# Optimization experiments

Measured on AMD Instinct MI355X. Metric: run time of the kernel, lower is better.

Reference implementation:

```python
import jax, jax.numpy as jnp
from jax import lax
import numpy as np

D_MODEL = 2048
BATCH = 1
SEQ = 16384
DEPTH = 2

D_FF = 5632
NORM_EPS = 1e-6
NEG = -1e30

A_HEADS = 4
A_DQK = 128
A_DV = 256
A_WIDTH = A_HEADS * A_DV
A_CHUNK = 64

B_HEADS = 8
B_Q_LORA = 384
B_KV_LORA = 256
B_NOPE = 128
B_ROPE = 64
B_DV = 128
B_QBLOCK = 128
ROPE_BASE = 10000.0

C_WIDTH = 1024
C_BLOCKS = 8
C_BLOCK_DIM = C_WIDTH // C_BLOCKS
C_CONV = 4
C_POW = 8.0

N_BRANCH = 3
BR_WIDTH = 1024

IN_SPLITS = (A_HEADS * A_DQK, A_HEADS * A_DQK, A_WIDTH, A_HEADS, A_HEADS, A_WIDTH,
             B_Q_LORA, B_KV_LORA, B_ROPE,
             C_WIDTH,
             N_BRANCH * D_MODEL)
N_IN = sum(IN_SPLITS)


def rmsnorm(x, g):
    xf = x.astype(jnp.float32)
    y = xf * lax.rsqrt(jnp.mean(xf * xf, axis=-1, keepdims=True) + NORM_EPS)
    return (y * g.astype(jnp.float32)).astype(x.dtype)


def swiglu(x, w_gate, w_up, w_down):
    return (jax.nn.silu(x @ w_gate) * (x @ w_up)) @ w_down


def apply_rope(x, cos, sin):
    xf = x.astype(jnp.float32)
    x1, x2 = jnp.split(xf, 2, axis=-1)
    return jnp.concatenate([x1 * cos - x2 * sin, x1 * sin + x2 * cos], axis=-1).astype(x.dtype)


def _to_chunks(t):
    b, s, h = t.shape[:3]
    t = t.reshape((b, s // A_CHUNK, A_CHUNK, h) + t.shape[3:])
    perm = (1, 0, 3, 2) + tuple(range(4, t.ndim))
    return t.transpose(perm)


def mlstm_chunkwise(q, k, v, i_pre, f_pre):
    b, s, h, _ = q.shape
    qf = q.astype(jnp.float32) * (A_DQK ** -0.5)
    kf = k.astype(jnp.float32)
    vf = v.astype(jnp.float32)
    log_i = i_pre.astype(jnp.float32)
    log_f = jax.nn.log_sigmoid(f_pre.astype(jnp.float32))
    xs = (_to_chunks(qf), _to_chunks(kf), _to_chunks(vf), _to_chunks(log_i), _to_chunks(log_f))
    causal = jnp.tril(jnp.ones((A_CHUNK, A_CHUNK), dtype=bool))

    def step(carry, inp):
        c_prev, n_prev, m_prev = carry
        qc, kc, vc, ic, lfc = inp
        bcum = jnp.cumsum(lfc, axis=-1)
        b_tot = bcum[..., -1]
        d_intra = bcum[..., :, None] - bcum[..., None, :] + ic[..., None, :]
        d_intra = jnp.where(causal, d_intra, NEG)
        d_inter = bcum + m_prev[..., None]
        m_t = jnp.maximum(jnp.max(d_intra, axis=-1), d_inter)
        w_intra = jnp.exp(d_intra - m_t[..., None])
        w_inter = jnp.exp(d_inter - m_t)
        sc = jnp.einsum('bhtd,bhsd->bhts', qc, kc) * w_intra
        num = (jnp.einsum('bhts,bhsv->bhtv', sc, vc)
               + w_inter[..., None] * jnp.einsum('bhtd,bhdv->bhtv', qc, c_prev))
        den = jnp.sum(sc, axis=-1) + w_inter * jnp.einsum('bhtd,bhd->bht', qc, n_prev)
        h_out = num / jnp.maximum(jnp.abs(den), jnp.exp(-m_t))[..., None]
        d_state = b_tot[..., None] - bcum + ic
        m_new = jnp.maximum(b_tot + m_prev, jnp.max(d_state, axis=-1))
        w_state = jnp.exp(d_state - m_new[..., None])
        w_prev = jnp.exp(b_tot + m_prev - m_new)
        c_new = w_prev[..., None, None] * c_prev + jnp.einsum('bhs,bhsd,bhsv->bhdv', w_state, kc, vc)
        n_new = w_prev[..., None] * n_prev + jnp.einsum('bhs,bhsd->bhd', w_state, kc)
        return (c_new, n_new, m_new), h_out

    init = (jnp.zeros((b, h, A_DQK, A_DV), jnp.float32),
            jnp.zeros((b, h, A_DQK), jnp.float32),
            jnp.full((b, h), NEG, jnp.float32))
    _, hs = lax.scan(step, init, xs)
    return hs.transpose(1, 0, 3, 2, 4).reshape(b, s, h, A_DV)


def mla_attention(q, k, v):
    b, s, h, dk = q.shape
    nb = s // B_QBLOCK
    scale = (B_NOPE + B_ROPE) ** -0.5
    qb = q.reshape(b, nb, B_QBLOCK, h, dk).transpose(1, 0, 2, 3, 4)
    kpos = jnp.arange(s)

    def block(args):
        qblk, start = args
        sc = jnp.einsum('bqhd,bkhd->bhqk', qblk, k).astype(jnp.float32) * scale
        qpos = start + jnp.arange(B_QBLOCK)
        sc = jnp.where(kpos[None, :] <= qpos[:, None], sc, NEG)
        p = jax.nn.softmax(sc, axis=-1)
        return jnp.einsum('bhqk,bkhd->bqhd', p.astype(v.dtype), v)

    out = lax.map(block, (qb, jnp.arange(nb) * B_QBLOCK))
    return out.transpose(1, 0, 2, 3, 4).reshape(b, s, h * B_DV)


def causal_depthwise_conv(x, w, bias):
    y = lax.conv_general_dilated(x, w[:, None, :].astype(x.dtype), window_strides=(1,),
                                 padding=[(C_CONV - 1, 0)],
                                 dimension_numbers=('NWC', 'WIO', 'NWC'),
                                 feature_group_count=x.shape[-1])
    return y + bias


def rg_lru(x, w_a, b_a, w_x, b_x, lam):
    b, s, c = x.shape
    xb = x.reshape(b, s, C_BLOCKS, C_BLOCK_DIM)
    r = jax.nn.sigmoid(jnp.einsum('bsnd,nde->bsne', xb, w_a).reshape(b, s, c) + b_a).astype(jnp.float32)
    gi = jax.nn.sigmoid(jnp.einsum('bsnd,nde->bsne', xb, w_x).reshape(b, s, c) + b_x).astype(jnp.float32)
    log_a = -C_POW * r * jax.nn.softplus(-lam.astype(jnp.float32))
    a = jnp.exp(log_a)
    u = jnp.sqrt(-jnp.expm1(2.0 * log_a)) * (gi * x.astype(jnp.float32))

    def combine(left, right):
        a1, b1 = left
        a2, b2 = right
        return a1 * a2, a2 * b1 + b2

    _, h = lax.associative_scan(combine, (a, u), axis=1)
    return h.astype(x.dtype)


def hybrid_layer(x, cos, sin, ffn1_norm, ffn1_w_gate, ffn1_w_up, ffn1_w_down, mix_norm, w_in,
                 mlstm_gate_bias, mlstm_out_norm, mla_q_norm, mla_w_uq, mla_kv_norm, mla_w_ukv,
                 lru_conv_w, lru_conv_b, lru_w_a, lru_b_a, lru_w_x, lru_b_x, lru_lambda,
                 w_branch, w_out, ffn2_norm, ffn2_w_gate, ffn2_w_up, ffn2_w_down):
    b, s, _ = x.shape
    x = x + 0.5 * swiglu(rmsnorm(x, ffn1_norm), ffn1_w_gate, ffn1_w_up, ffn1_w_down)

    u = rmsnorm(x, mix_norm)
    proj = u @ w_in
    offsets = np.cumsum(IN_SPLITS)[:-1].tolist()
    (a_q, a_k, a_v, a_i, a_f, a_o, b_cq, b_ckv, b_kr, c_x, gates) = jnp.split(proj, offsets, axis=-1)

    h_a = mlstm_chunkwise(a_q.reshape(b, s, A_HEADS, A_DQK), a_k.reshape(b, s, A_HEADS, A_DQK),
                          a_v.reshape(b, s, A_HEADS, A_DV),
                          a_i + mlstm_gate_bias[:A_HEADS], a_f + mlstm_gate_bias[A_HEADS:])
    h_a = rmsnorm(h_a, mlstm_out_norm.reshape(A_HEADS, A_DV)).reshape(b, s, A_WIDTH)
    y_a = (jax.nn.sigmoid(a_o.astype(jnp.float32)) * h_a).astype(x.dtype)

    q = (rmsnorm(b_cq, mla_q_norm) @ mla_w_uq).reshape(b, s, B_HEADS, B_NOPE + B_ROPE)
    q_nope, q_rope = jnp.split(q, [B_NOPE], axis=-1)
    q_rope = apply_rope(q_rope, cos[None, :, None, :], sin[None, :, None, :])
    kv = (rmsnorm(b_ckv, mla_kv_norm) @ mla_w_ukv).reshape(b, s, B_HEADS, B_NOPE + B_DV)
    k_nope, v_b = jnp.split(kv, [B_NOPE], axis=-1)
    k_rope = apply_rope(b_kr, cos[None], sin[None])
    k_b = jnp.concatenate([k_nope, jnp.broadcast_to(k_rope[:, :, None, :], (b, s, B_HEADS, B_ROPE))], axis=-1)
    q_b = jnp.concatenate([q_nope, q_rope], axis=-1)
    y_b = mla_attention(q_b, k_b, v_b)

    xc = causal_depthwise_conv(c_x, lru_conv_w, lru_conv_b)
    y_c = rg_lru(xc, lru_w_a, lru_b_a, lru_w_x, lru_b_x, lru_lambda)

    branches = jnp.stack([y_a, y_b, y_c], axis=2)
    proj_b = jnp.einsum('bsjc,jcd->bsjd', branches, w_branch)
    g = jax.nn.sigmoid(gates.reshape(b, s, N_BRANCH, D_MODEL))
    z = jnp.sum(g * proj_b, axis=2)
    x = x + z @ w_out

    x = x + 0.5 * swiglu(rmsnorm(x, ffn2_norm), ffn2_w_gate, ffn2_w_up, ffn2_w_down)
    return x


def setup_inputs(seed: int = 0) -> dict:
    key = jax.random.key(seed)
    ks = jax.random.split(key, 32)
    f32 = jnp.float32
    L = DEPTH

    def nrm(k, shape, fan_in):
        return jax.random.normal(k, shape, f32) * (fan_in ** -0.5)

    def gain(k, shape):
        return 1.0 + 0.01 * jax.random.normal(k, shape, f32)

    f_bias = jnp.linspace(3.0, 6.0, A_HEADS, dtype=f32)[None, :] + 0.01 * jax.random.normal(ks[7], (L, A_HEADS), f32)
    i_bias = 0.1 * jax.random.normal(ks[8], (L, A_HEADS), f32)
    a8 = jax.random.uniform(ks[20], (L, C_WIDTH), f32, 0.9, 0.999)
    a_base = a8 ** (1.0 / C_POW)
    lam = jnp.log(a_base) - jnp.log1p(-a_base)
    return {
        "x": jax.random.normal(ks[0], (BATCH, SEQ, D_MODEL), f32),
        "ffn1_norm": gain(ks[1], (L, D_MODEL)),
        "ffn1_w_gate": nrm(ks[2], (L, D_MODEL, D_FF), D_MODEL),
        "ffn1_w_up": nrm(ks[3], (L, D_MODEL, D_FF), D_MODEL),
        "ffn1_w_down": nrm(ks[4], (L, D_FF, D_MODEL), D_FF),
        "mix_norm": gain(ks[5], (L, D_MODEL)),
        "w_in": nrm(ks[6], (L, D_MODEL, N_IN), D_MODEL),
        "mlstm_gate_bias": jnp.concatenate([i_bias, f_bias], axis=-1),
        "mlstm_out_norm": gain(ks[9], (L, A_WIDTH)),
        "mla_q_norm": gain(ks[10], (L, B_Q_LORA)),
        "mla_w_uq": nrm(ks[11], (L, B_Q_LORA, B_HEADS * (B_NOPE + B_ROPE)), B_Q_LORA),
        "mla_kv_norm": gain(ks[12], (L, B_KV_LORA)),
        "mla_w_ukv": nrm(ks[13], (L, B_KV_LORA, B_HEADS * (B_NOPE + B_DV)), B_KV_LORA),
        "lru_conv_w": nrm(ks[14], (L, C_CONV, C_WIDTH), C_CONV),
        "lru_conv_b": 0.01 * jax.random.normal(ks[15], (L, C_WIDTH), f32),
        "lru_w_a": nrm(ks[16], (L, C_BLOCKS, C_BLOCK_DIM, C_BLOCK_DIM), C_BLOCK_DIM),
        "lru_b_a": 0.01 * jax.random.normal(ks[17], (L, C_WIDTH), f32),
        "lru_w_x": nrm(ks[18], (L, C_BLOCKS, C_BLOCK_DIM, C_BLOCK_DIM), C_BLOCK_DIM),
        "lru_b_x": 0.01 * jax.random.normal(ks[19], (L, C_WIDTH), f32),
        "lru_lambda": lam,
        "w_branch": nrm(ks[21], (L, N_BRANCH, BR_WIDTH, D_MODEL), BR_WIDTH),
        "w_out": nrm(ks[22], (L, D_MODEL, D_MODEL), D_MODEL),
        "ffn2_norm": gain(ks[23], (L, D_MODEL)),
        "ffn2_w_gate": nrm(ks[24], (L, D_MODEL, D_FF), D_MODEL),
        "ffn2_w_up": nrm(ks[25], (L, D_MODEL, D_FF), D_MODEL),
        "ffn2_w_down": nrm(ks[26], (L, D_FF, D_MODEL), D_FF),
        "final_norm": gain(ks[27], (D_MODEL,)),
    }


def reference(x, ffn1_norm, ffn1_w_gate, ffn1_w_up, ffn1_w_down, mix_norm, w_in,
              mlstm_gate_bias, mlstm_out_norm, mla_q_norm, mla_w_uq, mla_kv_norm, mla_w_ukv,
              lru_conv_w, lru_conv_b, lru_w_a, lru_b_a, lru_w_x, lru_b_x, lru_lambda,
              w_branch, w_out, ffn2_norm, ffn2_w_gate, ffn2_w_up, ffn2_w_down, final_norm):
    s = x.shape[1]
    pos = jnp.arange(s, dtype=jnp.float32)
    inv_freq = jnp.power(ROPE_BASE, -jnp.arange(0, B_ROPE, 2, dtype=jnp.float32) / B_ROPE)
    ang = pos[:, None] * inv_freq[None, :]
    cos, sin = jnp.cos(ang), jnp.sin(ang)
    for l in range(DEPTH):
        x = hybrid_layer(x, cos, sin, ffn1_norm[l], ffn1_w_gate[l], ffn1_w_up[l], ffn1_w_down[l],
                         mix_norm[l], w_in[l], mlstm_gate_bias[l], mlstm_out_norm[l],
                         mla_q_norm[l], mla_w_uq[l], mla_kv_norm[l], mla_w_ukv[l],
                         lru_conv_w[l], lru_conv_b[l], lru_w_a[l], lru_b_a[l], lru_w_x[l], lru_b_x[l],
# ... rest of the reference not shown
```

## Files before the change

### kernel.hip

```cpp
#include <hip/hip_runtime.h>
#include <hip/hip_cooperative_groups.h>
#include <cstdio>
#include <cstdint>
namespace cg = cooperative_groups;

#define DI __device__ __forceinline__
#define LAS __attribute__((address_space(3)))
typedef unsigned short bf16_t;
typedef short bf16x8 __attribute__((ext_vector_type(8)));
typedef short s16x4 __attribute__((ext_vector_type(4)));
typedef float f32x2 __attribute__((ext_vector_type(2)));
typedef float f32x4 __attribute__((ext_vector_type(4)));
typedef float f32x16 __attribute__((ext_vector_type(16)));
typedef unsigned u32x2 __attribute__((ext_vector_type(2)));
typedef unsigned u32x4 __attribute__((ext_vector_type(4)));
typedef __bf16 bf16x2_t __attribute__((ext_vector_type(2)));

constexpr int S = 16384, DM = 2048, FF = 5632, NIN = 10952, NP = 11008;
constexpr float EPS = 1e-6f;
constexpr int PC_Q = 0, PC_K = 512, PC_V = 1024, PC_O = 2048, PC_CQ = 3072, PC_CKV = 3456, PC_KR = 3712, PC_CX = 3776, PC_G = 4800, PC_I = 10944, PC_F = 10948;
constexpr float MQS = 0.08838834764831845f;
constexpr float AQS = 0.07216878364870322f * 1.4426950408889634f;

constexpr size_t MiB = 1u << 20;
// ... 283 lines not shown
                    else { wl.z = pk2(la[0], la[1]); wl.w = pk2(la[2], la[3]); wu.z = pk2(uu[0], uu[1]); wu.w = pk2(uu[2], uu[3]); } }
                *(u32x4*)(LA + (size_t)row * NP + ch0) = wl;
                *(u32x4*)(XC + (size_t)row * 1024 + ch0) = wu;
                asm volatile("" ::: "memory"); }
        }
    }
};
struct EpiMerge {
    static constexpr bool PERM = true;
    bf16_t* Z; const bf16_t* G; int first;
    DI void operator()(const Acc& acc, const Unit& u, int wr, int wc, int fr, int fq) const {
        const int row0 = u.pm * BM + wr * 64 + fr, col0 = u.pn * BM + wc * 32 + 8 * fq;
#pragma unroll
        for (int ai = 0; ai < 2; ++ai) {
            u32x4 gw[4][2], zw[4][2];
#pragma unroll
            for (int m = 0; m < 4; ++m) { const int row = row0 + ai * HALF + m * 16;
#pragma unroll
                for (int bj = 0; bj < 2; ++bj) { const int c = col0 + bj * HALF; gw[m][bj] = *(const u32x4*)(G + (size_t)row * NP + c);
                    zw[m][bj] = first ? (u32x4){0u, 0u, 0u, 0u} : *(const u32x4*)(Z + (size_t)row * DM + c); } }
            __builtin_amdgcn_sched_barrier(0);
#pragma unroll
            for (int m = 0; m < 4; ++m) { const int row = row0 + ai * HALF + m * 16;
#pragma unroll
                for (int bj = 0; bj < 2; ++bj) { const int c = col0 + bj * HALF;
                    const u32x4 g4 = gw[m][bj], z4 = zw[m][bj];
                    const float gv[8] = {bflo(g4.x), bfhi(g4.x), bflo(g4.y), bfhi(g4.y), bflo(g4.z), bfhi(g4.z), bflo(g4.w), bfhi(g4.w)};
                    const float zv[8] = {bflo(z4.x), bfhi(z4.x), bflo(z4.y), bfhi(z4.y), bflo(z4.z), bfhi(z4.z), bflo(z4.w), bfhi(z4.w)};
                    float o[8];
#pragma unroll
                    for (int n = 0; n < 2; ++n)
#pragma unroll
                        for (int j = 0; j < 4; ++j) o[n * 4 + j] = zv[n * 4 + j] + sigmoidf_(gv[n * 4 + j]) * acc[ai][bj][m][n][j];
                    u32x4 w; w.x = pk2(o[0], o[1]); w.y = pk2(o[2], o[3]); w.z = pk2(o[4], o[5]); w.w = pk2(o[6], o[7]);
                    *(u32x4*)(Z + (size_t)row * DM + c) = w; } }
            __builtin_amdgcn_sched_barrier(0);
        }
    }
};
}

DI int map_row(int map, int n) {
    switch (map) {
        case 1: return ((n >> 7) << 8) + (n & 127);
        case 2: return ((n >> 7) << 8) + 128 + (n & 127);
        case 3: { if (n < 2048) return n; if (n < 2052) return PC_I + n - 2048; if (n < 2056) return PC_F + n - 2052; if (n < 3080) return PC_O + n - 2056; if (n < 3464) return PC_CQ + n - 3080;
                  if (n < 3720) return PC_CKV + n - 3464; if (n < 3784) return PC_KR + n - 3720; if (n < 4808) return PC_CX + n - 3784; return PC_G + n - 4808; }
        case 4: { const int hh = n / 192, dd = n - hh * 192; if (dd < 128) return n; const int jj = dd - 128; return hh * 192 + 128 + (jj < 32 ? 2 * jj : 2 * (jj - 32) + 1); }
        case 5: { const int hh = n >> 8, dd = n & 255; return dd < 128 ? hh * 128 + dd : 1024 + hh * 128 + dd - 128; }
        default: return n;
    }
}
DI void convert_mat(const float* W, int K, int N, bf16_t* WT, int map, int& rot) {
    const int tid_ = opaque_tid(), lane = tid_ & 63, gw = blockIdx.x * 8 + (tid_ >> 6), ngw = gridDim.x * 8, r = lane >> 3, c = lane & 7;
    const int nnb = (N + 31) >> 5, nkb = K >> 6, nitems = nnb * nkb;
    int it = gw - rot; if (it < 0) it += ngw;
    for (; it < nitems; it += 2 * ngw) {
        const int it2 = it + ngw; const bool two = it2 < nitems;
        const int nbA = it / nkb, kbA = it - nbA * nkb, nA = nbA * 32 + 4 * c, kA = kbA * 64 + 8 * r;
        const int nbB = two ? it2 / nkb : nbA, kbB = two ? it2 - nbB * nkb : kbA, nB = nbB * 32 + 4 * c, kB = kbB * 64 + 8 * r;
        const bool okA = nA < N, okB = two && nB < N;
        f32x4 va[8], vb[8];
        if (okA) { const float* src = W + (size_t)kA * N + nA;
#pragma unroll
            for (int i = 0; i < 8; ++i) va[i] = *(const f32x4*)(src + (size_t)i * N); }
        if (okB) { const float* src = W + (size_t)kB * N + nB;
#pragma unroll
            for (int i = 0; i < 8; ++i) vb[i] = *(const f32x4*)(src + (size_t)i * N); }
        __builtin_amdgcn_sched_barrier(0);
#define CV_STORE(v, n0, k0) do { u32x4 o; \
            o.x = pk2(v[0].x, v[1].x); o.y = pk2(v[2].x, v[3].x); o.z = pk2(v[4].x, v[5].x); o.w = pk2(v[6].x, v[7].x); *(u32x4*)(WT + (size_t)map_row(map, (n0)) * K + (k0)) = o; \
            o.x = pk2(v[0].y, v[1].y); o.y = pk2(v[2].y, v[3].y); o.z = pk2(v[4].y, v[5].y); o.w = pk2(v[6].y, v[7].y); *(u32x4*)(WT + (size_t)map_row(map, (n0) + 1) * K + (k0)) = o; \
            o.x = pk2(v[0].z, v[1].z); o.y = pk2(v[2].z, v[3].z); o.z = pk2(v[4].z, v[5].z); o.w = pk2(v[6].z, v[7].z); *(u32x4*)(WT + (size_t)map_row(map, (n0) + 2) * K + (k0)) = o; \
            o.x = pk2(v[0].w, v[1].w); o.y = pk2(v[2].w, v[3].w); o.z = pk2(v[4].w, v[5].w); o.w = pk2(v[6].w, v[7].w); *(u32x4*)(WT + (size_t)map_row(map, (n0) + 3) * K + (k0)) = o; } while (0)
        if (okA) CV_STORE(va, nA, kA);
        if (okB) CV_STORE(vb, nB, kB);
#undef CV_STORE
    }
    rot = (rot + nitems) % ngw;
}

DI void rmsnorm_rows(const float* X, const float* g, bf16_t* O) {
    const int tid_ = opaque_tid(), lane = tid_ & 63, gw = blockIdx.x * 8 + (tid_ >> 6), ngw = gridDim.x * 8;
    f32x4 gv[8];
#pragma unroll
    for (int j = 0; j < 8; ++j) gv[j] = ((const f32x4*)g)[lane + 64 * j];
    for (int r = gw; r < S; r += ngw) {
        const f32x4* xr = (const f32x4*)(X + (size_t)r * DM) + lane; f32x4 v[8]; float s = 0.f;
#pragma unroll
        for (int j = 0; j < 8; ++j) { v[j] = xr[64 * j]; s += (v[j].x * v[j].x + v[j].y * v[j].y) + (v[j].z * v[j].z + v[j].w * v[j].w); }
        const float rstd = 1.f / sqrtf(wave_sum(s) * (1.f / DM) + EPS);
        u32x2* o8 = (u32x2*)(O + (size_t)r * DM) + lane;
#pragma unroll
        for (int j = 0; j < 8; ++j) { u32x2 w; w.x = pk2(v[j].x * rstd * gv[j].x, v[j].y * rstd * gv[j].y); w.y = pk2(v[j].z * rstd * gv[j].z, v[j].w * rstd * gv[j].w); o8[64 * j] = w; }
    }
}
DI void final_norm_rows(float* X, const float* g) {
    const int tid_ = opaque_tid(), lane = tid_ & 63, gw = blockIdx.x * 8 + (tid_ >> 6), ngw = gridDim.x * 8;
    f32x4 gv[8];
#pragma unroll
    for (int j = 0; j < 8; ++j) gv[j] = ((const f32x4*)g)[lane + 64 * j];
    for (int r = gw; r < S; r += ngw) {
        f32x4* xr = (f32x4*)(X + (size_t)r * DM) + lane; f32x4 v[8]; float s = 0.f;
#pragma unroll
        for (int j = 0; j < 8; ++j) { v[j] = xr[64 * j]; s += (v[j].x * v[j].x + v[j].y * v[j].y) + (v[j].z * v[j].z + v[j].w * v[j].w); }
        const float rstd = 1.f / sqrtf(wave_sum(s) * (1.f / DM) + EPS);
#pragma unroll
        for (int j = 0; j < 8; ++j) xr[64 * j] = v[j] * rstd * gv[j];
    }
}
DI void prep_rows(bf16_t* P, const float* qn, const float* kvn, const float* cw, const float* cb, const f32x2* tab, bf16_t* XC) {
    const int tid_ = opaque_tid(), lane = tid_ & 63, gw = blockIdx.x * 8 + (tid_ >> 6), ngw = gridDim.x * 8;
    f32x2 qg[3], kg[2], cbv[8], cwv[8][4];
#pragma unroll
    for (int k = 0; k < 3; ++k) qg[k] = *(const f32x2*)(qn + 128 * k + 2 * lane);
#pragma unroll
    for (int k = 0; k < 2; ++k) kg[k] = *(const f32x2*)(kvn + 128 * k + 2 * lane);
#pragma unroll
    for (int k = 0; k < 8; ++k) { cbv[k] = *(const f32x2*)(cb + 128 * k + 2 * lane);
#pragma unroll
        for (int jj = 0; jj < 4; ++jj) cwv[k][jj] = *(const f32x2*)(cw + jj * 1024 + 128 * k + 2 * lane); }
    for (int t = gw; t < S; t += ngw) {
        bf16_t* row = P + (size_t)t * NP;
        unsigned wq[3], wk[2], wc[8][4];
#pragma unroll
        for (int k = 0; k < 3; ++k) wq[k] = *(const unsigned*)(row + PC_CQ + 128 * k + 2 * lane);
#pragma unroll
        for (int k = 0; k < 2; ++k) wk[k] = *(const unsigned*)(row + PC_CKV + 128 * k + 2 * lane);
        const int j = lane & 31; const float x1 = bf2f(row[PC_KR + j]), x2 = bf2f(row[PC_KR + 32 + j]); const f32x2 cs = tab[(size_t)t * 32 + j];
#pragma unroll
        for (int k = 0; k < 8; ++k)
#pragma unroll
            for (int jj = 0; jj < 4; ++jj) { const int tt = t - 3 + jj; wc[k][jj] = tt >= 0 ? *(const unsigned*)(P + (size_t)tt * NP + PC_CX + 128 * k + 2 * lane) : 0u; }
        __builtin_amdgcn_sched_barrier(0);
        { float s = 0.f;
#pragma unroll
          for (int k = 0; k < 3; ++k) { const float a = bflo(wq[k]), b = bfhi(wq[k]); s += a * a + b * b; }
          const float rstd = 1.f / sqrtf(wave_sum(s) * (1.f / 384.f) + EPS);
#pragma unroll
          for (int k = 0; k < 3; ++k) *(unsigned*)(row + PC_CQ + 128 * k + 2 * lane) = pk2(bflo(wq[k]) * rstd * qg[k].x, bfhi(wq[k]) * rstd * qg[k].y); }
        { float s = 0.f;
#pragma unroll
          for (int k = 0; k < 2; ++k) { const float a = bflo(wk[k]), b = bfhi(wk[k]); s += a * a + b * b; }
          const float rstd = 1.f / sqrtf(wave_sum(s) * (1.f / 256.f) + EPS);
#pragma unroll
          for (int k = 0; k < 2; ++k) *(unsigned*)(row + PC_CKV + 128 * k + 2 * lane) = pk2(bflo(wk[k]) * rstd * kg[k].x, bfhi(wk[k]) * rstd * kg[k].y); }
        { const unsigned o = pk2(x1 * cs.x - x2 * cs.y, x1 * cs.y + x2 * cs.x); if (lane < 32) *(unsigned*)(row + PC_KR + 2 * j) = o; }
#pragma unroll
        for (int k = 0; k < 8; ++k) { float a0 = cbv[k].x, a1 = cbv[k].y;
#pragma unroll
            for (int jj = 0; jj < 4; ++jj) { a0 += cwv[k][jj].x * bflo(wc[k][jj]); a1 += cwv[k][jj].y * bfhi(wc[k][jj]); }
            *(unsigned*)(XC + (size_t)t * 1024 + 128 * k + 2 * lane) = pk2(a0, a1); }
    }
}

DI void lru_p1(const bf16_t* LA, const bf16_t* U, float* CA, float* CH) {
    const int tid = opaque_tid();
    for (int c = blockIdx.x; c < 256; c += gridDim.x) {
        float h0 = 0.f, h1 = 0.f, s0 = 0.f, s1 = 0.f;
#pragma unroll 1
        for (int t0 = 0; t0 < 64; t0 += 16) {
            unsigned lw[16], uw[16];
#pragma unroll
            for (int i = 0; i < 16; ++i) { const size_t row = (size_t)c * 64 + t0 + i; lw[i] = *(const unsigned*)(LA + row * NP + 2 * tid); uw[i] = *(const unsigned*)(U + row * 1024 + 2 * tid); }
#pragma unroll
            for (int i = 0; i < 16; ++i) { const float l0 = bflo(lw[i]), l1 = bfhi(lw[i]); s0 += l0; s1 += l1; h0 = __expf(l0) * h0 + bflo(uw[i]); h1 = __expf(l1) * h1 + bfhi(uw[i]); }
        }
        CA[c * 1024 + 2 * tid] = __expf(s0); CA[c * 1024 + 2 * tid + 1] = __expf(s1); CH[c * 1024 + 2 * tid] = h0; CH[c * 1024 + 2 * tid + 1] = h1;
    }
}
DI void lru_p2(const float* CA, const float* CH, float* CARRY) {
    const int tid = opaque_tid(), lane = tid & 63, gw = blockIdx.x * 8 + (tid >> 6), ngw = gridDim.x * 8;
    for (int ch = gw; ch < 1024; ch += ngw) {
        float a[4], hh[4];
#pragma unroll
        for (int i = 0; i < 4; ++i) { a[i] = CA[(4 * lane + i) * 1024 + ch]; hh[i] = CH[(4 * lane + i) * 1024 + ch]; }
        float A = a[0], H = hh[0];
#pragma unroll
        for (int i = 1; i < 4; ++i) { H = a[i] * H + hh[i]; A = A * a[i]; }
#pragma unroll
        for (int o = 1; o < 64; o <<= 1) { const float Ap = __shfl_up(A, o), Hp = __shfl_up(H, o); if (lane >= o) { H = A * Hp + H; A = A * Ap; } }
        float st = __shfl_up(H, 1); if (lane == 0) st = 0.f;
#pragma unroll
        for (int i = 0; i < 4; ++i) { CARRY[(4 * lane + i) * 1024 + ch] = st; st = a[i] * st + hh[i]; }
    }
}
DI void lru_p3(const bf16_t* LA, const bf16_t* U, const float* CARRY, bf16_t* Y) {
    const int tid = opaque_tid();
    for (int c = blockIdx.x; c < 256; c += gridDim.x) {
        float h0 = CARRY[c * 1024 + 2 * tid], h1 = CARRY[c * 1024 + 2 * tid + 1];
#pragma unroll 1
        for (int t0 = 0; t0 < 64; t0 += 16) {
            unsigned lw[16], uw[16];
#pragma unroll
            for (int i = 0; i < 16; ++i) { const size_t row = (size_t)c * 64 + t0 + i; lw[i] = *(const unsigned*)(LA + row * NP + 2 * tid); uw[i] = *(const unsigned*)(U + row * 1024 + 2 * tid); }
            asm volatile("" ::: "memory");
#pragma unroll
            for (int i = 0; i < 16; ++i) { const size_t row = (size_t)c * 64 + t0 + i; h0 = __expf(bflo(lw[i])) * h0 + bflo(uw[i]); h1 = __expf(bfhi(lw[i])) * h1 + bfhi(uw[i]);
                *(unsigned*)(Y + row * 3072 + 2048 + 2 * tid) = pk2(h0, h1); }
            asm volatile("" ::: "memory");
        }
    }
}

DI void mlstm_a(LAS unsigned char* smem, const bf16_t* P, const float* gbias, bf16_t* CS, float* SMALL) {
    const int tid = opaque_tid(), lane = tid & 63, wid = tid >> 6, l31 = lane & 31, h = lane >> 5, q4 = (lane & 15) >> 2, p4 = lane & 3, blk = (lane >> 4) & 1;
    LAS float* sw = (LAS float*)smem;
    LAS unsigned char* Ks = smem + 1024;
    LAS unsigned char* Vs = smem + 1024 + 20480;
    for (int uid = blockIdx.x; uid < 1024; uid += gridDim.x) {
        const int c = uid >> 2, hh = uid & 3; const size_t row0 = (size_t)c * 64;
        if (wid == 0) {
            const bf16_t* r = P + (row0 + lane) * NP;
            const float li = bf2f(r[PC_I + hh]) + gbias[hh], lf = logsigmoid_(bf2f(r[PC_F + hh]) + gbias[4 + hh]);
            const float bc = wave_incl_scan(lf, lane), bt = __shfl(bc, 63), ds = bt - bc + li, M = wave_max(ds);
            sw[lane] = expf(ds - M);
            if (lane == 0) { SMALL[SM_BT + uid] = bt; SMALL[SM_MC + uid] = M; }
        }
        __syncthreads();
#pragma unroll
        for (int i = 0; i < 2; ++i) { const int id = tid + 512 * i, s = id >> 4, d8 = (id & 15) * 8; const u32x4 v = *(const u32x4*)(P + (row0 + s) * NP + PC_K + hh * 128 + d8); const float w = sw[s];
            u32x4 o; o.x = pk2(bflo(v.x) * w, bfhi(v.x) * w); o.y = pk2(bflo(v.y) * w, bfhi(v.y) * w); o.z = pk2(bflo(v.z) * w, bfhi(v.z) * w); o.w = pk2(bflo(v.w) * w, bfhi(v.w) * w);
            *(LAS u32x4*)(Ks + s * 320 + d8 * 2) = o; }
#pragma unroll
        for (int i = 0; i < 4; ++i) { const int id = tid + 512 * i, s = id >> 5, d8 = (id & 31) * 8; *(LAS u32x4*)(Vs + s * 576 + d8 * 2) = *(const u32x4*)(P + (row0 + s) * NP + PC_V + hh * 256 + d8); }
        __syncthreads();
        f32x16 acc[4];
#pragma unroll
        for (int d = 0; d < 4; ++d)
#pragma unroll
            for (int i = 0; i < 16; ++i) acc[d][i] = 0.f;
#pragma unroll
        for (int kk = 0; kk < 4; ++kk) {
            const bf16x8 vf = tr_frag(Vs + (16 * kk + 8 * h + q4) * 576 + (32 * wid + 16 * blk) * 2 + 8 * p4, 576);
#pragma unroll
            for (int d = 0; d < 4; ++d) { const bf16x8 kf = tr_frag(Ks + (16 * kk + 8 * h + q4) * 320 + (32 * d + 16 * blk) * 2 + 8 * p4, 320); acc[d] = mfma32(kf, vf, acc[d]); }
        }
        bf16_t* cs = CS + (size_t)uid * 32768 + (32 * wid + l31) * 128;
#pragma unroll
        for (int d = 0; d < 4; ++d)
#pragma unroll
            for (int g = 0; g < 4; ++g) { u32x2 w; w.x = pk2(acc[d][4 * g], acc[d][4 * g + 1]); w.y = pk2(acc[d][4 * g + 2], acc[d][4 * g + 3]); *(u32x2*)(cs + 32 * d + 8 * g + 4 * h) = w; }
        if (tid < 128) { float s = 0.f;
#pragma unroll 8
            for (int t = 0; t < 64; ++t) s += bf2f(*(LAS const bf16_t*)(Ks + t * 320 + tid * 2));
            SMALL[SM_DN + uid * 128 + tid] = s; }
        __syncthreads();
    }
}
DI void mlstm_b(LAS unsigned char* smem, bf16_t* CS, float* SMALL) {
    const int tid = opaque_tid();
    LAS float* dec = (LAS float*)smem; LAS float* inj = dec + 1024;
    LAS float* sbt = inj + 1024; LAS float* smc = sbt + 1024;
    sbt[tid] = SMALL[SM_BT + tid]; sbt[tid + 512] = SMALL[SM_BT + tid + 512]; smc[tid] = SMALL[SM_MC + tid]; smc[tid + 512] = SMALL[SM_MC + tid + 512];
    __syncthreads();
    if (tid < 4) { float m = -1e30f;
        for (int c = 0; c < 256; ++c) { const float bt = sbt[c * 4 + tid], M = smc[c * 4 + tid]; sbt[c * 4 + tid] = m;
            const float mn = fmaxf(bt + m, M); dec[tid * 256 + c] = __expf(bt + m - mn); inj[tid * 256 + c] = __expf(M - mn); m = mn; } }
    __syncthreads();
    if (blockIdx.x == 0) { SMALL[SM_MPREV + tid] = sbt[tid]; SMALL[SM_MPREV + tid + 512] = sbt[tid + 512]; }
    for (int e = blockIdx.x * 512 + tid; e < 131072; e += gridDim.x * 512) {
        const int hh = e >> 15, idx = e & 32767; bf16_t* pp = CS + (size_t)hh * 32768 + idx; float st = 0.f;
        bf16_t d[32];
#pragma unroll
        for (int i = 0; i < 32; ++i) d[i] = pp[(size_t)i * 131072];
#pragma unroll 1
        for (int c0 = 0; c0 < 256; c0 += 32) {
            bf16_t dn[32];
            const int cn = c0 + 32 < 256 ? c0 + 32 : c0;
#pragma unroll
            for (int i = 0; i < 32; ++i) dn[i] = pp[(size_t)(cn + i) * 131072];
            asm volatile("" ::: "memory");
#pragma unroll
            for (int i = 0; i < 32; ++i) { pp[(size_t)(c0 + i) * 131072] = f2bf(st); st = dec[hh * 256 + c0 + i] * st + inj[hh * 256 + c0 + i] * bf2f(d[i]); }
            asm volatile("" ::: "memory");
#pragma unroll
            for (int i = 0; i < 32; ++i) d[i] = dn[i];
        }
    }
    if (blockIdx.x == gridDim.x - 1) { const int hh = tid >> 7; float* pp = SMALL + SM_DN + tid; float st = 0.f;
#pragma unroll 1
        for (int c0 = 0; c0 < 256; c0 += 32) {
            float d[32];
#pragma unroll
            for (int i = 0; i < 32; ++i) d[i] = pp[(c0 + i) * 512];
            asm volatile("" ::: "memory");
#pragma unroll
            for (int i = 0; i < 32; ++i) { pp[(c0 + i) * 512] = st; st = dec[hh * 256 + c0 + i] * st + inj[hh * 256 + c0 + i] * d[i]; }
            asm volatile("" ::: "memory");
        } }
    __syncthreads();
}
DI void mlstm_c(LAS unsigned char* smem, const bf16_t* P, const float* gbias, const float* onorm, const bf16_t* CS, const float* SMALL, bf16_t* Y) {
    const int tid = opaque_tid(), lane = tid & 63, wid = tid >> 6, l31 = lane & 31, h = lane >> 5, q4 = (lane & 15) >> 2, p4 = lane & 3, blk = (lane >> 4) & 1;
    LAS float* sbc = (LAS float*)smem; LAS float* sav = sbc + 64; LAS float* snp = sbc + 128; LAS float* sx = sbc + 256;
    LAS unsigned char* Qs = smem + 2048;
    LAS unsigned char* Ks = Qs + 17408;
    LAS unsigned char* Vs = Ks + 17408;
    const int tb = wid & 1, dvq = wid >> 1, t = 32 * tb + l31, pr = pi32(l31);
    for (int uid = blockIdx.x; uid < 1024; uid += gridDim.x) {
        const int c = uid >> 2, hh = uid & 3; const size_t row0 = (size_t)c * 64;
        if (wid == 0) {
            const bf16_t* r = P + (row0 + lane) * NP;
            const float li = bf2f(r[PC_I + hh]) + gbias[hh], lf = logsigmoid_(bf2f(r[PC_F + hh]) + gbias[4 + hh]);
            const float bc = wave_incl_scan(lf, lane);
            sbc[lane] = bc; sav[lane] = li - bc;
        }
        if (tid >= 64 && tid < 192) snp[tid - 64] = SMALL[SM_DN + uid * 128 + tid - 64];
#pragma unroll
        for (int i = 0; i < 2; ++i) { const int id = tid + 512 * i, s = id >> 4, d8 = (id & 15) * 8;
            *(LAS u32x4*)(Qs + s * 272 + d8 * 2) = *(const u32x4*)(P + (row0 + s) * NP + PC_Q + hh * 128 + d8);
            *(LAS u32x4*)(Ks + s * 272 + d8 * 2) = *(const u32x4*)(P + (row0 + s) * NP + PC_K + hh * 128 + d8); }
#pragma unroll
        for (int i = 0; i < 4; ++i) { const int id = tid + 512 * i, s = id >> 5, d8 = (id & 31) * 8; *(LAS u32x4*)(Vs + s * 576 + d8 * 2) = *(const u32x4*)(P + (row0 + s) * NP + PC_V + hh * 256 + d8); }
        __syncthreads();
        const float mprev = SMALL[SM_MPREV + uid];
        bf16x8 qf[8];
#pragma unroll
        for (int ks = 0; ks < 8; ++ks) qf[ks] = *(const LAS bf16x8*)(Qs + t * 272 + (16 * ks + 8 * h) * 2);
        f32x16 st0, st1;
#pragma unroll
        for (int i = 0; i < 16; ++i) { st0[i] = 0.f; st1[i] = 0.f; }
#pragma unroll
        for (int ks = 0; ks < 8; ++ks) { const bf16x8 a0 = *(const LAS bf16x8*)(Ks + pr * 272 + (16 * ks + 8 * h) * 2); st0 = mfma32(a0, qf[ks], st0);
            if (tb) { const bf16x8 a1 = *(const LAS bf16x8*)(Ks + (32 + pr) * 272 + (16 * ks + 8 * h) * 2); st1 = mfma32(a1, qf[ks], st1); } }
        const float bt = sbc[t];
        float mx = -1e30f;
#pragma unroll
        for (int i = 0; i < 16; ++i) { const int s = 16 * (i >> 3) + 8 * h + (i & 7); if (s <= t) mx = fmaxf(mx, sav[s]); if (tb) mx = fmaxf(mx, (s + 32 <= t) ? sav[s + 32] : -1e30f); }
        mx = fmaxf(mx, __shfl_xor(mx, 32));
        const float mt = bt + fmaxf(mprev, mx);
        float den = 0.f;
#pragma unroll
        for (int i = 0; i < 16; ++i) { const int s = 16 * (i >> 3) + 8 * h + (i & 7);
            const float w0 = (s <= t) ? __expf(bt + sav[s] - mt) * MQS : 0.f; st0[i] *= w0; den += st0[i];
            const float w1 = (tb && (s + 32 <= t)) ? __expf(bt + sav[s + 32] - mt) * MQS : 0.f; st1[i] *= w1; den += st1[i]; }
        den += __shfl_xor(den, 32);
        float qn = 0.f;
#pragma unroll
        for (int ks = 0; ks < 8; ++ks)
#pragma unroll
            for (int j = 0; j < 8; ++j) qn += bf2f((bf16_t)qf[ks][j]) * snp[16 * ks + 8 * h + j];
        qn += __shfl_xor(qn, 32);
        const float wi = expf(bt + mprev - mt) * MQS;
        den += wi * qn;
        const float dinv = 1.f / fmaxf(fabsf(den), expf(-mt));
        bf16x8 pf[4];
        pf[0] = pack8(st0[0], st0[1], st0[2], st0[3], st0[4], st0[5], st0[6], st0[7]); pf[1] = pack8(st0[8], st0[9], st0[10], st0[11], st0[12], st0[13], st0[14], st0[15]);
        pf[2] = pack8(st1[0], st1[1], st1[2], st1[3], st1[4], st1[5], st1[6], st1[7]); pf[3] = pack8(st1[8], st1[9], st1[10], st1[11], st1[12], st1[13], st1[14], st1[15]);
        float hv[2][16]; float ss = 0.f;
#pragma unroll
        for (int db = 0; db < 2; ++db) { const int dvb = 2 * dvq + db;
            f32x16 a1, a2;
#pragma unroll
            for (int i = 0; i < 16; ++i) { a1[i] = 0.f; a2[i] = 0.f; }
#pragma unroll
            for (int sb = 0; sb < 2; ++sb)
#pragma unroll
                for (int kk = 0; kk < 2; ++kk) { if (sb <= tb) { const bf16x8 vf = tr_frag(Vs + (32 * sb + 16 * kk + 8 * h + q4) * 576 + (32 * dvb + 16 * blk) * 2 + 8 * p4, 576); a1 = mfma32(vf, pf[2 * sb + kk], a1); } }
            const bf16_t* cp = CS + (size_t)uid * 32768 + (32 * dvb + l31) * 128 + 8 * h;
#pragma unroll
            for (int ks = 0; ks < 8; ++ks) { const bf16x8 cf = *(const bf16x8*)(cp + 16 * ks); a2 = mfma32(cf, qf[ks], a2); }
#pragma unroll
            for (int i = 0; i < 16; ++i) { const float v = (a1[i] + wi * a2[i]) * dinv; hv[db][i] = v; ss += v * v; }
        }
        ss += __shfl_xor(ss, 32);
        if (h == 0) sx[(tb * 4 + dvq) * 32 + l31] = ss;
        __syncthreads();
        const float tot = (sx[(tb * 4 + 0) * 32 + l31] + sx[(tb * 4 + 1) * 32 + l31]) + (sx[(tb * 4 + 2) * 32 + l31] + sx[(tb * 4 + 3) * 32 + l31]);
        const float rstd = 1.f / sqrtf(tot * (1.f / 256.f) + EPS);
        f32x4 gnv[2][4]; u32x2 ogv[2][4];
#pragma unroll
        for (int db = 0; db < 2; ++db)
#pragma unroll
            for (int g = 0; g < 4; ++g) { const int col = hh * 256 + 32 * (2 * dvq + db) + 8 * g + 4 * h; gnv[db][g] = *(const f32x4*)(onorm + col); ogv[db][g] = *(const u32x2*)(P + (row0 + t) * NP + PC_O + col); }
        __builtin_amdgcn_sched_barrier(0);
#pragma unroll
        for (int db = 0; db < 2; ++db)
#pragma unroll
            for (int g = 0; g < 4; ++g) { const int col = hh * 256 + 32 * (2 * dvq + db) + 8 * g + 4 * h;
                const f32x4 gn = gnv[db][g]; const u32x2 og = ogv[db][g];
                const float o0 = hv[db][4 * g] * rstd * gn.x * sigmoidf_(bflo(og.x)), o1 = hv[db][4 * g + 1] * rstd * gn.y * sigmoidf_(bfhi(og.x));
                const float o2 = hv[db][4 * g + 2] * rstd * gn.z * sigmoidf_(bflo(og.y)), o3 = hv[db][4 * g + 3] * rstd * gn.w * sigmoidf_(bfhi(og.y));
                u32x2 w; w.x = pk2(o0, o1); w.y = pk2(o2, o3); *(u32x2*)(Y + (row0 + t) * 3072 + col) = w; }
        __syncthreads();
    }
}

DI void attn_unit(LAS unsigned char* smem, int hh, int qb, const bf16_t* Q, const bf16_t* KN, const bf16_t* P, const bf16_t* VT, bf16_t* Y) {
    const int tid = opaque_tid(), lane = tid & 63, wid = __builtin_amdgcn_readfirstlane(tid >> 6), l31 = lane & 31, h = lane >> 5;
    LAS unsigned char* Kb = smem; LAS unsigned char* Vb = smem + 51200;
    const int q0 = qb * 256, qw = q0 + 32 * wid, q = qw + l31, NT = 4 * qb + 4;
    bf16x8 qf[12];
#pragma unroll
    for (int ks = 0; ks < 12; ++ks) qf[ks] = *(const bf16x8*)(Q + (size_t)q * 1536 + hh * 192 + 16 * ks + 8 * h);
    f32x16 o[4];
#pragma unroll
    for (int d = 0; d < 4; ++d)
#pragma unroll
        for (int i = 0; i < 16; ++i) o[d][i] = 0.f;
    float mref = 0.f, lrun = 0.f; bool first = true;
    const bf16_t* ksrc0; const bf16_t* ksrc2; const bf16_t* vsrc0; int kdst0, kdst2, vdst0;
    { const int row = tid >> 4, ch = tid & 15; ksrc0 = KN + (size_t)row * 1024 + hh * 128 + 8 * ch; kdst0 = row * 400 + ch * 16; }
    { const int row = tid >> 3, ch = tid & 7; ksrc2 = P + (size_t)row * NP + PC_KR + 8 * ch; kdst2 = row * 400 + 256 + ch * 16; }
    { const int d = tid >> 3, ch = tid & 7; vsrc0 = VT + (size_t)(hh * 128 + d) * S + 8 * ch; vdst0 = d * 144 + ch * 16; }
    u32x4 kr[3], vr[2];
#define ATT_LOAD(tt) do { kr[0] = *(const u32x4*)(ksrc0 + (size_t)(tt) * 65536); kr[1] = *(const u32x4*)(ksrc0 + (size_t)(tt) * 65536 + 32 * 1024); kr[2] = *(const u32x4*)(ksrc2 + (size_t)(tt) * (64 * NP)); \
        vr[0] = *(const u32x4*)(vsrc0 + (size_t)(tt) * 64); vr[1] = *(const u32x4*)(vsrc0 + (size_t)(tt) * 64 + (size_t)64 * S); } while (0)
#define ATT_WRITE(kbuf, vslot) do { *(LAS u32x4*)(Kb + (kbuf) * 25600 + kdst0) = kr[0]; *(LAS u32x4*)(Kb + (kbuf) * 25600 + kdst0 + 32 * 400) = kr[1]; *(LAS u32x4*)(Kb + (kbuf) * 25600 + kdst2) = kr[2]; \
        *(LAS u32x4*)(Vb + (vslot) * 18432 + vdst0) = vr[0]; *(LAS u32x4*)(Vb + (vslot) * 18432 + vdst0 + 64 * 144) = vr[1]; } while (0)
#define ATT_BAR() do { asm volatile("s_waitcnt lgkmcnt(0)" ::: "memory"); __builtin_amdgcn_s_barrier(); asm volatile("" ::: "memory"); } while (0)
    ATT_LOAD(0);
    ATT_WRITE(0, 0);
    ATT_BAR();
    const int koff = pi32(l31) * 400 + 16 * h, voff = l31 * 144 + 16 * h;
#define SB() __builtin_amdgcn_sched_barrier(0)
#define KFR(kb, ks, b) (*(const LAS bf16x8*)((kb) + (b) * 32 * 400 + (ks) * 32))
#define VFR(vb, d, kk) (*(const LAS bf16x8*)((vb) + (d) * 32 * 144 + (kk) * 32))
    int vs = 0;
    for (int t = 0; t < NT; ++t) {
        const int kc = t & 1, vn = vs == 2 ? 0 : vs + 1;
        if (t + 1 < NT) ATT_LOAD(t + 1);
        if (64 * t <= qw + 31) {
            LAS const unsigned char* kb = Kb + kc * 25600 + koff; LAS const unsigned char* vb = Vb + vs * 18432 + voff;
            f32x16 s0, s1;
#pragma unroll
            for (int i = 0; i < 16; ++i) { s0[i] = 0.f; s1[i] = 0.f; }
            bf16x8 fa[4], fb[4];
            fa[0] = KFR(kb, 0, 0); fa[1] = KFR(kb, 0, 1); fa[2] = KFR(kb, 1, 0); fa[3] = KFR(kb, 1, 1); SB();
#pragma unroll
            for (int st = 0; st < 6; st += 2) {
                fb[0] = KFR(kb, 2 * st + 2, 0); fb[1] = KFR(kb, 2 * st + 2, 1); fb[2] = KFR(kb, 2 * st + 3, 0); fb[3] = KFR(kb, 2 * st + 3, 1); SB();
                s0 = mfma32(fa[0], qf[2 * st], s0); s1 = mfma32(fa[1], qf[2 * st], s1); s0 = mfma32(fa[2], qf[2 * st + 1], s0); s1 = mfma32(fa[3], qf[2 * st + 1], s1); SB();
                if (st + 2 < 6) { fa[0] = KFR(kb, 2 * st + 4, 0); fa[1] = KFR(kb, 2 * st + 4, 1); fa[2] = KFR(kb, 2 * st + 5, 0); fa[3] = KFR(kb, 2 * st + 5, 1); }
                else { fa[0] = VFR(vb, 0, 0); fa[1] = VFR(vb, 0, 1); fa[2] = VFR(vb, 0, 2); fa[3] = VFR(vb, 0, 3); }
                SB();
                s0 = mfma32(fb[0], qf[2 * st + 2], s0); s1 = mfma32(fb[1], qf[2 * st + 2], s1); s0 = mfma32(fb[2], qf[2 * st + 3], s0); s1 = mfma32(fb[3], qf[2 * st + 3], s1); SB();
            }
            if (64 * t + 63 > qw) {
#pragma unroll
                for (int i = 0; i < 16; ++i) { const int kv = 64 * t + 16 * (i >> 3) + 8 * h + (i & 7); if (kv > q) s0[i] = -1e30f; if (kv + 32 > q) s1[i] = -1e30f; }
            }
            float mx = fmaxf(s0[0], s1[0]);
#pragma unroll
            for (int i = 1; i < 16; ++i) mx = fmaxf(mx, fmaxf(s0[i], s1[i]));
            mx = fmaxf(mx, __shfl_xor(mx, 32));
            if (first || __any(mx - mref > 8.f)) {
                const float dl = first ? mx : fmaxf(mx - mref, 0.f);
                mref += dl;
                if (!first) { const float f = __builtin_amdgcn_exp2f(-dl); lrun *= f;
#pragma unroll
                    for (int d = 0; d < 4; ++d)
#pragma unroll
                        for (int i = 0; i < 16; ++i) o[d][i] *= f; }
                first = false; }
            float rs = 0.f;
#pragma unroll
            for (int i = 0; i < 16; ++i) { s0[i] = __builtin_amdgcn_exp2f(s0[i] - mref); s1[i] = __builtin_amdgcn_exp2f(s1[i] - mref); rs += s0[i] + s1[i]; }
            lrun += rs;
            bf16x8 pf[4];
            pf[0] = pack8(s0[0], s0[1], s0[2], s0[3], s0[4], s0[5], s0[6], s0[7]); pf[1] = pack8(s0[8], s0[9], s0[10], s0[11], s0[12], s0[13], s0[14], s0[15]);
            pf[2] = pack8(s1[0], s1[1], s1[2], s1[3], s1[4], s1[5], s1[6], s1[7]); pf[3] = pack8(s1[8], s1[9], s1[10], s1[11], s1[12], s1[13], s1[14], s1[15]);
            SB();
            fb[0] = VFR(vb, 1, 0); fb[1] = VFR(vb, 1, 1); fb[2] = VFR(vb, 1, 2); fb[3] = VFR(vb, 1, 3); SB();
            o[0] = mfma32(fa[0], pf[0], o[0]); o[0] = mfma32(fa[1], pf[1], o[0]); o[0] = mfma32(fa[2], pf[2], o[0]); o[0] = mfma32(fa[3], pf[3], o[0]); SB();
            fa[0] = VFR(vb, 2, 0); fa[1] = VFR(vb, 2, 1); fa[2] = VFR(vb, 2, 2); fa[3] = VFR(vb, 2, 3); SB();
            o[1] = mfma32(fb[0], pf[0], o[1]); o[1] = mfma32(fb[1], pf[1], o[1]); o[1] = mfma32(fb[2], pf[2], o[1]); o[1] = mfma32(fb[3], pf[3], o[1]); SB();
            fb[0] = VFR(vb, 3, 0); fb[1] = VFR(vb, 3, 1); fb[2] = VFR(vb, 3, 2); fb[3] = VFR(vb, 3, 3); SB();
            o[2] = mfma32(fa[0], pf[0], o[2]); o[2] = mfma32(fa[1], pf[1], o[2]); o[2] = mfma32(fa[2], pf[2], o[2]); o[2] = mfma32(fa[3], pf[3], o[2]); SB();
// ... 196 lines not shown
```

Baseline: 8.579 ms.

## Software-prefetch next work item in norm, LRU scan and mLSTM phases

Adds register double-buffering to the row-wise RMSNorm and final-norm loops, so the next row is loaded while the current one is normalised. The LRU chunk passes now load all 64 timesteps up front instead of in groups of 16, and both mLSTM phases prefetch the next unit's K/V/Q tiles and gate scalars into registers before computing the current unit. The aim is to hide global-memory latency in these memory-bound phases. The cost is much higher register pressure, which may lower occupancy or cause spills.

Result: no change. 8.543 ms (-0.4%).

```diff
diff --git a/kernel.hip b/kernel.hip
--- a/kernel.hip
+++ b/kernel.hip
@@ -389,31 +389,52 @@
 
 DI void rmsnorm_rows(const float* X, const float* g, bf16_t* O) {
     const int tid_ = opaque_tid(), lane = tid_ & 63, gw = blockIdx.x * 8 + (tid_ >> 6), ngw = gridDim.x * 8;
-    f32x4 gv[8];
+    f32x4 gv[8], v[8], vn[8];
 #pragma unroll
     for (int j = 0; j < 8; ++j) gv[j] = ((const f32x4*)g)[lane + 64 * j];
+    if (gw < S) {
+#pragma unroll
+        for (int j = 0; j < 8; ++j) v[j] = ((const f32x4*)(X + (size_t)gw * DM) + lane)[64 * j]; }
     for (int r = gw; r < S; r += ngw) {
-        const f32x4* xr = (const f32x4*)(X + (size_t)r * DM) + lane; f32x4 v[8]; float s = 0.f;
-#pragma unroll
-        for (int j = 0; j < 8; ++j) { v[j] = xr[64 * j]; s += (v[j].x * v[j].x + v[j].y * v[j].y) + (v[j].z * v[j].z + v[j].w * v[j].w); }
+        const int rn = r + ngw < S ? r + ngw : r;
+#pragma unroll
+        for (int j = 0; j < 8; ++j) vn[j] = ((const f32x4*)(X + (size_t)rn * DM) + lane)[64 * j];
+        __builtin_amdgcn_sched_barrier(0);
+        float s = 0.f;
+#pragma unroll
+        for (int j = 0; j < 8; ++j) s += (v[j].x * v[j].x + v[j].y * v[j].y) + (v[j].z * v[j].z + v[j].w * v[j].w);
         const float rstd = 1.f / sqrtf(wave_sum(s) * (1.f / DM) + EPS);
         u32x2* o8 = (u32x2*)(O + (size_t)r * DM) + lane;
 #pragma unroll
         for (int j = 0; j < 8; ++j) { u32x2 w; w.x = pk2(v[j].x * rstd * gv[j].x, v[j].y * rstd * gv[j].y); w.y = pk2(v[j].z * rstd * gv[j].z, v[j].w * rstd * gv[j].w); o8[64 * j] = w; }
+        __builtin_amdgcn_sched_barrier(0);
+#pragma unroll
+        for (int j = 0; j < 8; ++j) v[j] = vn[j];
     }
 }
 DI void final_norm_rows(float* X, const float* g) {
     const int tid_ = opaque_tid(), lane = tid_ & 63, gw = blockIdx.x * 8 + (tid_ >> 6), ngw = gridDim.x * 8;
-    f32x4 gv[8];
+    f32x4 gv[8], v[8], vn[8];
 #pragma unroll
     for (int j = 0; j < 8; ++j) gv[j] = ((const f32x4*)g)[lane + 64 * j];
+    if (gw < S) {
+#pragma unroll
+        for (int j = 0; j < 8; ++j) v[j] = ((const f32x4*)(X + (size_t)gw * DM) + lane)[64 * j]; }
     for (int r = gw; r < S; r += ngw) {
-        f32x4* xr = (f32x4*)(X + (size_t)r * DM) + lane; f32x4 v[8]; float s = 0.f;
-#pragma unroll
-        for (int j = 0; j < 8; ++j) { v[j] = xr[64 * j]; s += (v[j].x * v[j].x + v[j].y * v[j].y) + (v[j].z * v[j].z + v[j].w * v[j].w); }
+        const int rn = r + ngw < S ? r + ngw : r;
+#pragma unroll
+        for (int j = 0; j < 8; ++j) vn[j] = ((const f32x4*)(X + (size_t)rn * DM) + lane)[64 * j];
+        __builtin_amdgcn_sched_barrier(0);
+        float s = 0.f;
+#pragma unroll
+        for (int j = 0; j < 8; ++j) s += (v[j].x * v[j].x + v[j].y * v[j].y) + (v[j].z * v[j].z + v[j].w * v[j].w);
         const float rstd = 1.f / sqrtf(wave_sum(s) * (1.f / DM) + EPS);
+        f32x4* xr = (f32x4*)(X + (size_t)r * DM) + lane;
 #pragma unroll
         for (int j = 0; j < 8; ++j) xr[64 * j] = v[j] * rstd * gv[j];
+        __builtin_amdgcn_sched_barrier(0);
+#pragma unroll
+        for (int j = 0; j < 8; ++j) v[j] = vn[j];
     }
 }
 DI void prep_rows(bf16_t* P, const float* qn, const float* kvn, const float* cw, const float* cb, const f32x2* tab, bf16_t* XC) {
@@ -465,14 +486,11 @@
     const int tid = opaque_tid();
     for (int c = blockIdx.x; c < 256; c += gridDim.x) {
         float h0 = 0.f, h1 = 0.f, s0 = 0.f, s1 = 0.f;
-#pragma unroll 1
-        for (int t0 = 0; t0 < 64; t0 += 16) {
-            unsigned lw[16], uw[16];
-#pragma unroll
-            for (int i = 0; i < 16; ++i) { const size_t row = (size_t)c * 64 + t0 + i; lw[i] = *(const unsigned*)(LA + row * NP + 2 * tid); uw[i] = *(const unsigned*)(U + row * 1024 + 2 * tid); }
-#pragma unroll
-            for (int i = 0; i < 16; ++i) { const float l0 = bflo(lw[i]), l1 = bfhi(lw[i]); s0 += l0; s1 += l1; h0 = __expf(l0) * h0 + bflo(uw[i]); h1 = __expf(l1) * h1 + bfhi(uw[i]); }
-        }
+        unsigned lw[64], uw[64];
+#pragma unroll
+        for (int i = 0; i < 64; ++i) { const size_t row = (size_t)c * 64 + i; lw[i] = *(const unsigned*)(LA + row * NP + 2 * tid); uw[i] = *(const unsigned*)(U + row * 1024 + 2 * tid); }
+#pragma unroll
+        for (int i = 0; i < 64; ++i) { const float l0 = bflo(lw[i]), l1 = bfhi(lw[i]); s0 += l0; s1 += l1; h0 = __expf(l0) * h0 + bflo(uw[i]); h1 = __expf(l1) * h1 + bfhi(uw[i]); }
         CA[c * 1024 + 2 * tid] = __expf(s0); CA[c * 1024 + 2 * tid + 1] = __expf(s1); CH[c * 1024 + 2 * tid] = h0; CH[c * 1024 + 2 * tid + 1] = h1;
     }
 }
@@ -496,17 +514,13 @@
     const int tid = opaque_tid();
     for (int c = blockIdx.x; c < 256; c += gridDim.x) {
         float h0 = CARRY[c * 1024 + 2 * tid], h1 = CARRY[c * 1024 + 2 * tid + 1];
-#pragma unroll 1
-        for (int t0 = 0; t0 < 64; t0 += 16) {
-            unsigned lw[16], uw[16];
-#pragma unroll
-            for (int i = 0; i < 16; ++i) { const size_t row = (size_t)c * 64 + t0 + i; lw[i] = *(const unsigned*)(LA + row * NP + 2 * tid); uw[i] = *(const unsigned*)(U + row * 1024 + 2 * tid); }
-            asm volatile("" ::: "memory");
-#pragma unroll
-            for (int i = 0; i < 16; ++i) { const size_t row = (size_t)c * 64 + t0 + i; h0 = __expf(bflo(lw[i])) * h0 + bflo(uw[i]); h1 = __expf(bfhi(lw[i])) * h1 + bfhi(uw[i]);
-                *(unsigned*)(Y + row * 3072 + 2048 + 2 * tid) = pk2(h0, h1); }
-            asm volatile("" ::: "memory");
-        }
+        unsigned lw[64], uw[64];
+#pragma unroll
+        for (int i = 0; i < 64; ++i) { const size_t row = (size_t)c * 64 + i; lw[i] = *(const unsigned*)(LA + row * NP + 2 * tid); uw[i] = *(const unsigned*)(U + row * 1024 + 2 * tid); }
+        __builtin_amdgcn_sched_barrier(0);
+#pragma unroll
+        for (int i = 0; i < 64; ++i) { const size_t row = (size_t)c * 64 + i; h0 = __expf(bflo(lw[i])) * h0 + bflo(uw[i]); h1 = __expf(bfhi(lw[i])) * h1 + bfhi(uw[i]);
+            *(unsigned*)(Y + row * 3072 + 2048 + 2 * tid) = pk2(h0, h1); }
     }
 }
 
@@ -515,23 +529,29 @@
     LAS float* sw = (LAS float*)smem;
     LAS unsigned char* Ks = smem + 1024;
     LAS unsigned char* Vs = smem + 1024 + 20480;
+    u32x4 kpre[2], vpre[4]; bf16_t gipre = 0, gfpre = 0;
+#define MA_LOAD(u_) do { const int c_ = (u_) >> 2, hh_ = (u_) & 3; const size_t r0_ = (size_t)c_ * 64; \
+        _Pragma("unroll") for (int i = 0; i < 2; ++i) { const int id = tid + 512 * i, s_ = id >> 4, d8 = (id & 15) * 8; kpre[i] = *(const u32x4*)(P + (r0_ + s_) * NP + PC_K + hh_ * 128 + d8); } \
+        _Pragma("unroll") for (int i = 0; i < 4; ++i) { const int id = tid + 512 * i, s_ = id >> 5, d8 = (id & 31) * 8; vpre[i] = *(const u32x4*)(P + (r0_ + s_) * NP + PC_V + hh_ * 256 + d8); } \
+        if (wid == 0) { const bf16_t* r_ = P + (r0_ + lane) * NP; gipre = r_[PC_I + hh_]; gfpre = r_[PC_F + hh_]; } } while (0)
+    if ((int)blockIdx.x < 1024) MA_LOAD((int)blockIdx.x);
     for (int uid = blockIdx.x; uid < 1024; uid += gridDim.x) {
-        const int c = uid >> 2, hh = uid & 3; const size_t row0 = (size_t)c * 64;
+        const int hh = uid & 3;
         if (wid == 0) {
-            const bf16_t* r = P + (row0 + lane) * NP;
-            const float li = bf2f(r[PC_I + hh]) + gbias[hh], lf = logsigmoid_(bf2f(r[PC_F + hh]) + gbias[4 + hh]);
+            const float li = bf2f(gipre) + gbias[hh], lf = logsigmoid_(bf2f(gfpre) + gbias[4 + hh]);
             const float bc = wave_incl_scan(lf, lane), bt = __shfl(bc, 63), ds = bt - bc + li, M = wave_max(ds);
             sw[lane] = expf(ds - M);
             if (lane == 0) { SMALL[SM_BT + uid] = bt; SMALL[SM_MC + uid] = M; }
         }
         __syncthreads();
 #pragma unroll
-        for (int i = 0; i < 2; ++i) { const int id = tid + 512 * i, s = id >> 4, d8 = (id & 15) * 8; const u32x4 v = *(const u32x4*)(P + (row0 + s) * NP + PC_K + hh * 128 + d8); const float w = sw[s];
+        for (int i = 0; i < 2; ++i) { const int id = tid + 512 * i, s = id >> 4, d8 = (id & 15) * 8; const u32x4 v = kpre[i]; const float w = sw[s];
             u32x4 o; o.x = pk2(bflo(v.x) * w, bfhi(v.x) * w); o.y = pk2(bflo(v.y) * w, bfhi(v.y) * w); o.z = pk2(bflo(v.z) * w, bfhi(v.z) * w); o.w = pk2(bflo(v.w) * w, bfhi(v.w) * w);
             *(LAS u32x4*)(Ks + s * 320 + d8 * 2) = o; }
 #pragma unroll
-        for (int i = 0; i < 4; ++i) { const int id = tid + 512 * i, s = id >> 5, d8 = (id & 31) * 8; *(LAS u32x4*)(Vs + s * 576 + d8 * 2) = *(const u32x4*)(P + (row0 + s) * NP + PC_V + hh * 256 + d8); }
+        for (int i = 0; i < 4; ++i) { const int id = tid + 512 * i, s = id >> 5, d8 = (id & 31) * 8; *(LAS u32x4*)(Vs + s * 576 + d8 * 2) = vpre[i]; }
         __syncthreads();
+        if (uid + (int)gridDim.x < 1024) MA_LOAD(uid + (int)gridDim.x);
         f32x16 acc[4];
 #pragma unroll
         for (int d = 0; d < 4; ++d)
@@ -554,6 +574,7 @@
             SMALL[SM_DN + uid * 128 + tid] = s; }
         __syncthreads();
     }
+#undef MA_LOAD
 }
 DI void mlstm_b(LAS unsigned char* smem, bf16_t* CS, float* SMALL) {
     const int tid = opaque_tid();
@@ -605,23 +626,31 @@
     LAS unsigned char* Ks = Qs + 17408;
     LAS unsigned char* Vs = Ks + 17408;
     const int tb = wid & 1, dvq = wid >> 1, t = 32 * tb + l31, pr = pi32(l31);
+    u32x4 qpre[2], kpre[2], vpre[4]; bf16_t gipre = 0, gfpre = 0; float nppre = 0.f, mppre = 0.f;
+#define MC_LOAD(u_) do { const int c_ = (u_) >> 2, hh_ = (u_) & 3; const size_t r0_ = (size_t)c_ * 64; \
+        _Pragma("unroll") for (int i = 0; i < 2; ++i) { const int id = tid + 512 * i, s_ = id >> 4, d8 = (id & 15) * 8; \
+            qpre[i] = *(const u32x4*)(P + (r0_ + s_) * NP + PC_Q + hh_ * 128 + d8); kpre[i] = *(const u32x4*)(P + (r0_ + s_) * NP + PC_K + hh_ * 128 + d8); } \
+        _Pragma("unroll") for (int i = 0; i < 4; ++i) { const int id = tid + 512 * i, s_ = id >> 5, d8 = (id & 31) * 8; vpre[i] = *(const u32x4*)(P + (r0_ + s_) * NP + PC_V + hh_ * 256 + d8); } \
+        if (wid == 0) { const bf16_t* r_ = P + (r0_ + lane) * NP; gipre = r_[PC_I + hh_]; gfpre = r_[PC_F + hh_]; } \
+        if (tid >= 64 && tid < 192) nppre = SMALL[SM_DN + (u_) * 128 + tid - 64]; \
+        mppre = SMALL[SM_MPREV + (u_)]; } while (0)
+    if ((int)blockIdx.x < 1024) MC_LOAD((int)blockIdx.x);
     for (int uid = blockIdx.x; uid < 1024; uid += gridDim.x) {
         const int c = uid >> 2, hh = uid & 3; const size_t row0 = (size_t)c * 64;
         if (wid == 0) {
-            const bf16_t* r = P + (row0 + lane) * NP;
-            const float li = bf2f(r[PC_I + hh]) + gbias[hh], lf = logsigmoid_(bf2f(r[PC_F + hh]) + gbias[4 + hh]);
+            const float li = bf2f(gipre) + gbias[hh], lf = logsigmoid_(bf2f(gfpre) + gbias[4 + hh]);
             const float bc = wave_incl_scan(lf, lane);
             sbc[lane] = bc; sav[lane] = li - bc;
         }
-        if (tid >= 64 && tid < 192) snp[tid - 64] = SMALL[SM_DN + uid * 128 + tid - 64];
+        if (tid >= 64 && tid < 192) snp[tid - 64] = nppre;
 #pragma unroll
         for (int i = 0; i < 2; ++i) { const int id = tid + 512 * i, s = id >> 4, d8 = (id & 15) * 8;
-            *(LAS u32x4*)(Qs + s * 272 + d8 * 2) = *(const u32x4*)(P + (row0 + s) * NP + PC_Q + hh * 128 + d8);
-            *(LAS u32x4*)(Ks + s * 272 + d8 * 2) = *(const u32x4*)(P + (row0 + s) * NP + PC_K + hh * 128 + d8); }
-#pragma unroll
-        for (int i = 0; i < 4; ++i) { const int id = tid + 512 * i, s = id >> 5, d8 = (id & 31) * 8; *(LAS u32x4*)(Vs + s * 576 + d8 * 2) = *(const u32x4*)(P + (row0 + s) * NP + PC_V + hh * 256 + d8); }
+            *(LAS u32x4*)(Qs + s * 272 + d8 * 2) = qpre[i]; *(LAS u32x4*)(Ks + s * 272 + d8 * 2) = kpre[i]; }
+#pragma unroll
+        for (int i = 0; i < 4; ++i) { const int id = tid + 512 * i, s = id >> 5, d8 = (id & 31) * 8; *(LAS u32x4*)(Vs + s * 576 + d8 * 2) = vpre[i]; }
+        const float mprev = mppre;
         __syncthreads();
-        const float mprev = SMALL[SM_MPREV + uid];
+        if (uid + (int)gridDim.x < 1024) MC_LOAD(uid + (int)gridDim.x);
         bf16x8 qf[8];
 #pragma unroll
         for (int ks = 0; ks < 8; ++ks) qf[ks] = *(const LAS bf16x8*)(Qs + t * 272 + (16 * ks + 8 * h) * 2);
@@ -692,6 +721,7 @@
                 u32x2 w; w.x = pk2(o0, o1); w.y = pk2(o2, o3); *(u32x2*)(Y + (row0 + t) * 3072 + col) = w; }
         __syncthreads();
     }
+#undef MC_LOAD
 }
 
 DI void attn_unit(LAS unsigned char* smem, int hh, int qb, const bf16_t* Q, const bf16_t* KN, const bf16_t* P, const bf16_t* VT, bf16_t* Y) {
```
